# Kernel optimization log

Hardware: AMD Instinct MI355X
Metric: run time of the kernel (lower is better)

Reference implementation:

```python
"""Hybrid flow-matching backbone: DEPTH DeepNorm post-norm layers over an un-noised context prefix and a latent grid.

Each layer (same weights for context and latent tokens):
  adaLN-modulated stream -> one combined input projection whose columns are split between
    (A) bidirectional multi-scale retention (8 heads, chunkwise-recurrent form, 2D axial rotary on latent q/k,
        per-head GroupNorm, swish output gate), and
    (B) a Conformer convolution module (GLU -> centred depthwise conv width 31 -> LayerNorm -> swish),
  concatenated over head groups -> one output projection -> gated residual with DeepNorm alpha -> LayerNorm;
  then an adaLN-modulated squared-ReLU MLP -> gated residual with alpha -> LayerNorm.
Context tokens are modulated by c_ctx and only read context; latent retention scans start from the final
context state of the same direction; the convolution treats context and latent as separate sequences.

Inputs:  x (BATCH, SEQ, D_MODEL), c (BATCH, D_MODEL), ctx (BATCH, CTX_LEN, D_MODEL), c_ctx (D_MODEL,),
         per-layer weights stacked on a leading DEPTH axis.
Output:  latent stream (BATCH, SEQ, D_MODEL).
"""
import jax
import jax.numpy as jnp
from jax import lax

D_MODEL = 1024
BATCH = 2
SEQ = 16384
DEPTH = 4

GRID_W = 64
CTX_LEN = 256
RET_HEADS = 8
RET_DK = 64
RET_DV = 64
QK_WIDTH = RET_HEADS * RET_DK
RET_WIDTH = RET_HEADS * RET_DV
CONV_CH = 512
CONV_WIDTH = 31
MIX_WIDTH = RET_WIDTH + CONV_CH
D_FF = 4 * D_MODEL
CHUNK = 128
ROPE_BASE = 10000.0
LN_EPS = 1e-5
DEEPNORM_ALPHA = (2 * DEPTH) ** 0.25
DEEPNORM_BETA = (8 * DEPTH) ** -0.25
Q_OFF = 0
K_OFF = Q_OFF + QK_WIDTH
V_OFF = K_OFF + QK_WIDTH
G_OFF = V_OFF + RET_WIDTH
A_OFF = G_OFF + RET_WIDTH
B_OFF = A_OFF + CONV_CH
IN_WIDTH = B_OFF + CONV_CH


def layer_norm(x, w, b):
    xf = x.astype(jnp.float32)
    mu = jnp.mean(xf, axis=-1, keepdims=True)
    var = jnp.mean(jnp.square(xf - mu), axis=-1, keepdims=True)
    y = (xf - mu) * lax.rsqrt(var + LN_EPS)
    return (y * w.astype(jnp.float32) + b.astype(jnp.float32)).astype(x.dtype)


def modulate(h, shift, scale):
    return h * (1.0 + scale) + shift


def adaln(cond, w_ada, b_ada):
    return jnp.split(jax.nn.silu(cond) @ w_ada + b_ada, 6, axis=-1)


def rope_tables(n):
    rows = n // GRID_W
    row = jnp.repeat(jnp.arange(rows, dtype=jnp.float32), GRID_W)
    col = jnp.tile(jnp.arange(GRID_W, dtype=jnp.float32), rows)
    n_freq = RET_DK // 4
    inv = ROPE_BASE ** (-jnp.arange(n_freq, dtype=jnp.float32) / n_freq)
    ang = jnp.concatenate([row[:, None] * inv, col[:, None] * inv], axis=-1)
    return jnp.cos(ang), jnp.sin(ang)


def apply_rope(t, cos, sin):
    c = cos.astype(t.dtype)
    s = sin.astype(t.dtype)
    t1 = t[..., 0::2]
    t2 = t[..., 1::2]
    return jnp.stack([t1 * c - t2 * s, t1 * s + t2 * c], axis=-1).reshape(t.shape)


def split_heads(t, d):
    b, n, _ = t.shape
    return t.reshape(b, n, RET_HEADS, d).transpose(0, 2, 1, 3)


def flip_seq(t):
    return t[:, :, ::-1]


def retention_scan(q, k, v, log_gamma, s0):
    """Chunkwise-recurrent retention S_n = gamma S_{n-1} + k_n^T v_n, o_n = q_n S_n, starting from s0.
    q, k (B, H, N, dk); v (B, H, N, dv); log_gamma (H,) negative; s0 (B, H, dk, dv)."""
    b, h, n, _ = q.shape
    dv = v.shape[-1]
    nc = n // CHUNK
    lg = log_gamma.astype(jnp.float32)[:, None]
    idx = jnp.arange(CHUNK, dtype=jnp.float32)
    diff = idx[:, None] - idx[None, :]
    intra = jnp.where(diff >= 0, jnp.exp(lg[:, :, None] * jnp.maximum(diff, 0.0)), 0.0)
    q_dec = jnp.exp(lg * (idx + 1.0))
    k_dec = jnp.exp(lg * (CHUNK - 1.0 - idx))
    c_dec = jnp.exp(lg * CHUNK)

    def chunks(t):
        return t.astype(jnp.float32).reshape(b, h, nc, CHUNK, t.shape[-1]).transpose(2, 0, 1, 3, 4)

    def step(s, qkv):
        qc, kc, vc = qkv
        scores = jnp.einsum('bhid,bhjd->bhij', qc, kc) * intra
        o = (jnp.einsum('bhij,bhjv->bhiv', scores, vc)
             + jnp.einsum('bhid,bhdv->bhiv', qc * q_dec[..., None], s))
        s = s * c_dec[..., None] + jnp.einsum('bhjd,bhjv->bhdv', kc * k_dec[..., None], vc)
        return s, o

    s_fin, o = lax.scan(step, s0.astype(jnp.float32), (chunks(q), chunks(k), chunks(v)))
    return o.transpose(1, 2, 0, 3, 4).reshape(b, h, n, dv), s_fin


def final_state(k, v, log_gamma):
    length = k.shape[2]
    lg = log_gamma.astype(jnp.float32)[:, None]
    w = jnp.exp(lg * (length - 1.0 - jnp.arange(length, dtype=jnp.float32)))
    return jnp.einsum('bhjd,bhjv->bhdv', k.astype(jnp.float32) * w[..., None], v.astype(jnp.float32))


def retention_readout(o, g, gn_w, gn_b):
    mu = jnp.mean(o, axis=-1, keepdims=True)
    var = jnp.mean(jnp.square(o - mu), axis=-1, keepdims=True)
    on = (o - mu) * lax.rsqrt(var + LN_EPS)
    b, h, n, dv = on.shape
    on = on.transpose(0, 2, 1, 3).reshape(b, n, h * dv)
    on = (on * gn_w.astype(jnp.float32) + gn_b.astype(jnp.float32)).astype(g.dtype)
    return jax.nn.silu(g) * on


def conformer_conv(a, gate, conv_w, conv_b, ln_w, ln_b):
    u = a * jax.nn.sigmoid(gate)
    u = lax.conv_general_dilated(
        u, conv_w[:, None, :], window_strides=(1,),
        padding=[(CONV_WIDTH // 2, CONV_WIDTH // 2)],
        dimension_numbers=('NWC', 'WIO', 'NWC'),
        feature_group_count=CONV_CH) + conv_b
    return jax.nn.silu(layer_norm(u, ln_w, ln_b))


def mixer_output(o_ret, p, gn_w, gn_b, conv_w, conv_b, cln_w, cln_b, w_out):
    ret = retention_readout(o_ret, p[..., G_OFF:A_OFF], gn_w, gn_b)
    conv = conformer_conv(p[..., A_OFF:B_OFF], p[..., B_OFF:IN_WIDTH], conv_w, conv_b, cln_w, cln_b)
    return jnp.concatenate([ret, conv], axis=-1) @ w_out


def mlp_sublayer(h, shift, scale, gate, w1, w2, ln_w, ln_b):
    y = jnp.square(jax.nn.relu(modulate(h, shift, scale) @ w1)) @ w2
    return layer_norm(DEEPNORM_ALPHA * h + gate * y, ln_w, ln_b)


def setup_inputs(seed: int = 0) -> dict:
    key = jax.random.key(seed)
    ks = jax.random.split(key, 22)
    f32 = jnp.float32

    def nrm(k, shape, s):
        return jax.random.normal(k, shape, f32) * s

    base_rate = jnp.log(-jnp.log1p(-(2.0 ** (-5.0 - jnp.arange(RET_HEADS, dtype=f32)))))
    v_scale = jnp.ones((IN_WIDTH,), f32).at[V_OFF:G_OFF].set(DEEPNORM_BETA)
    return {
        'x': nrm(ks[0], (BATCH, SEQ, D_MODEL), 1.0),
        'c': nrm(ks[1], (BATCH, D_MODEL), 1.0),
        'ctx': nrm(ks[2], (BATCH, CTX_LEN, D_MODEL), 1.0),
        'c_ctx': nrm(ks[3], (D_MODEL,), 1.0),
        'w_ada': nrm(ks[4], (DEPTH, D_MODEL, 6 * D_MODEL), 0.5 * D_MODEL ** -0.5),
        'b_ada': nrm(ks[5], (DEPTH, 6 * D_MODEL), 0.01),
        'w_in': nrm(ks[6], (DEPTH, D_MODEL, IN_WIDTH), D_MODEL ** -0.5) * v_scale,
        'ret_log_rate_fwd': base_rate + nrm(ks[7], (DEPTH, RET_HEADS), 0.1),
        'ret_log_rate_bwd': base_rate + nrm(ks[8], (DEPTH, RET_HEADS), 0.1),
        'ret_gn_w': 1.0 + nrm(ks[9], (DEPTH, RET_WIDTH), 0.02),
        'ret_gn_b': nrm(ks[10], (DEPTH, RET_WIDTH), 0.02),
        'conv_w': nrm(ks[11], (DEPTH, CONV_WIDTH, CONV_CH), CONV_WIDTH ** -0.5),
        'conv_b': nrm(ks[12], (DEPTH, CONV_CH), 0.02),
        'conv_ln_w': 1.0 + nrm(ks[13], (DEPTH, CONV_CH), 0.02),
        'conv_ln_b': nrm(ks[14], (DEPTH, CONV_CH), 0.02),
        'w_out': nrm(ks[15], (DEPTH, MIX_WIDTH, D_MODEL), DEEPNORM_BETA * MIX_WIDTH ** -0.5),
        'ln1_w': 1.0 + nrm(ks[16], (DEPTH, D_MODEL), 0.02),
        'ln1_b': nrm(ks[17], (DEPTH, D_MODEL), 0.02),
        'w_ff1': nrm(ks[18], (DEPTH, D_MODEL, D_FF), D_MODEL ** -0.5),
        'w_ff2': nrm(ks[19], (DEPTH, D_FF, D_MODEL), DEEPNORM_BETA * D_FF ** -0.5),
        'ln2_w': 1.0 + nrm(ks[20], (DEPTH, D_MODEL), 0.02),
        'ln2_b': nrm(ks[21], (DEPTH, D_MODEL), 0.02),
    }


def reference(x, c, ctx, c_ctx, w_ada, b_ada, w_in, ret_log_rate_fwd, ret_log_rate_bwd,
              ret_gn_w, ret_gn_b, conv_w, conv_b, conv_ln_w, conv_ln_b, w_out,
              ln1_w, ln1_b, w_ff1, w_ff2, ln2_w, ln2_b):
    n = x.shape[1]
    cos, sin = rope_tables(n)
    zero_state = jnp.zeros((x.shape[0], RET_HEADS, RET_DK, RET_DV), jnp.float32)

    for l in range(DEPTH):
        last = l == DEPTH - 1
        sh1, sc1, g1, sh2, sc2, g2 = [t[:, None, :] for t in adaln(c, w_ada[l], b_ada[l])]
        csh1, csc1, cg1, csh2, csc2, cg2 = adaln(c_ctx, w_ada[l], b_ada[l])
        lg_f = -jnp.exp(ret_log_rate_fwd[l])
        lg_b = -jnp.exp(ret_log_rate_bwd[l])

        hc = modulate(ctx, csh1, csc1)
        if last:
            pkv = hc @ w_in[l][:, K_OFF:G_OFF]
            kc = split_heads(pkv[..., :QK_WIDTH], RET_DK)
            vc = split_heads(pkv[..., QK_WIDTH:], RET_DV)
            s_f = final_state(kc, vc, lg_f)
            s_b = final_state(flip_seq(kc), flip_seq(vc), lg_b)
        else:
            pc = hc @ w_in[l]
            qc = split_heads(pc[..., Q_OFF:K_OFF], RET_DK)
            kc = split_heads(pc[..., K_OFF:V_OFF], RET_DK) * (RET_DK ** -0.5)
            vc = split_heads(pc[..., V_OFF:G_OFF], RET_DV)
            oc_f, s_f = retention_scan(qc, kc, vc, lg_f, zero_state)
            oc_b, s_b = retention_scan(flip_seq(qc), flip_seq(kc), flip_seq(vc), lg_b, zero_state)
            mix_c = mixer_output(oc_f + flip_seq(oc_b), pc, ret_gn_w[l], ret_gn_b[l],
                                 conv_w[l], conv_b[l], conv_ln_w[l], conv_ln_b[l], w_out[l])

        p = modulate(x, sh1, sc1) @ w_in[l]
        q = apply_rope(split_heads(p[..., Q_OFF:K_OFF], RET_DK), cos, sin)
        k = apply_rope(split_heads(p[..., K_OFF:V_OFF], RET_DK), cos, sin) * (RET_DK ** -0.5)
        v = split_heads(p[..., V_OFF:G_OFF], RET_DV)
        o_f, _ = retention_scan(q, k, v, lg_f, s_f)
        o_b, _ = retention_scan(flip_seq(q), flip_seq(k), flip_seq(v), lg_b, s_b)
        mix_x = mixer_output(o_f + flip_seq(o_b), p, ret_gn_w[l], ret_gn_b[l],
                             conv_w[l], conv_b[l], conv_ln_w[l], conv_ln_b[l], w_out[l])
        x = layer_norm(DEEPNORM_ALPHA * x + g1 * mix_x, ln1_w[l], ln1_b[l])
        x = mlp_sublayer(x, sh2, sc2, g2, w_ff1[l], w_ff2[l], ln2_w[l], ln2_b[l])

        if not last:
            ctx = layer_norm(DEEPNORM_ALPHA * ctx + cg1 * mix_c, ln1_w[l], ln1_b[l])
            ctx = mlp_sublayer(ctx, csh2, csc2, cg2, w_ff1[l], w_ff2[l], ln2_w[l], ln2_b[l])

    return x
```

## Files before the change

kernel.hip:

```cpp
#include <hip/hip_runtime.h>
#include <hip/hip_cooperative_groups.h>
#include <cstdio>
namespace cg = cooperative_groups;

#define LAS __attribute__((address_space(3)))
typedef unsigned short bf16_t;
typedef short bf16x8 __attribute__((ext_vector_type(8)));
typedef float f32x4 __attribute__((ext_vector_type(4)));
typedef unsigned u32x4 __attribute__((ext_vector_type(4)));
typedef unsigned u32x2 __attribute__((ext_vector_type(2)));

constexpr int DM = 1024, NLAT = 32768, MTOT = 33280, SEQL = 16384, DEPTH = 4;
constexpr int INW = 3072, DFF = 4096, NRC = 260  ;
constexpr float LN_EPS = 1e-5f;
constexpr float ALPHA = 1.681792830507429f;
constexpr float LOG2E = 1.4426950408889634f;

constexpr size_t OFF_WIN = 0;
constexpr size_t OFF_WOUT = OFF_WIN + (size_t)INW * DM * 2;
constexpr size_t OFF_WFF1 = OFF_WOUT + (size_t)DM * DM * 2;
constexpr size_t OFF_WFF2 = OFF_WFF1 + (size_t)DFF * DM * 2;
constexpr size_t OFF_ADA = OFF_WFF2 + (size_t)DFF * DM * 2;
constexpr size_t OFF_ROPE = OFF_ADA + (size_t)DEPTH * 3 * 6144 * 4;
constexpr size_t OFF_X = OFF_ROPE + 256 * 16 * 8;
constexpr size_t OFF_H = OFF_X + (size_t)MTOT * DM * 4;
constexpr size_t OFF_R = OFF_H + (size_t)MTOT * DM * 2;
constexpr size_t R_QKVG = 0;
constexpr size_t R_U = R_QKVG + (size_t)MTOT * 2048 * 2;
constexpr size_t R_KV = R_U + (size_t)MTOT * 512 * 2;
constexpr size_t R_ST = R_KV + (size_t)2 * NRC * 8 * 4096 * 4;
constexpr size_t R_END = R_ST + (size_t)2 * NRC * 8 * 4096 * 2;
constexpr size_t HM_BYTES = (size_t)MTOT * DFF * 2;
constexpr size_t WS_END = OFF_R + (R_END > HM_BYTES ? R_END : HM_BYTES);
constexpr size_t OFF_CTL = (WS_END + 255) / 256 * 256;
constexpr int XCD_BAR_WORDS_C = 3456;
constexpr size_t CTL_BYTES = (size_t)XCD_BAR_WORDS_C * 4;
constexpr size_t WS_NEED = OFF_CTL + CTL_BYTES;
constexpr int LDS_BYTES = 131072 + 64;

struct Params {
    const float *x, *c, *ctx, *c_ctx, *w_ada, *b_ada, *w_in, *rate_f, *rate_b, *gn_w, *gn_b, *conv_w, *conv_b, *cln_w, *cln_b, *w_out,
        *ln1_w, *ln1_b, *w_ff1, *w_ff2, *ln2_w, *ln2_b;
    float* out;
    unsigned char* ws;
};

__device__ __forceinline__ unsigned f2bf(float f) { unsigned u = __builtin_bit_cast(unsigned, f); return (u + 0x7fffu + ((u >> 16) & 1u)) >> 16; }
__device__ __forceinline__ float bf2f(unsigned b) { return __builtin_bit_cast(float, b << 16); }
__device__ __forceinline__ float bflo(unsigned u) { return __builtin_bit_cast(float, u << 16); }
__device__ __forceinline__ float bfhi(unsigned u) { return __builtin_bit_cast(float, u & 0xffff0000u); }
__device__ __forceinline__ unsigned cvt_pk_bf16(float lo, float hi) { unsigned r; asm volatile("v_cvt_pk_bf16_f32 %0, %1, %2" : "=v"(r) : "v"(lo), "v"(hi)); return r; }
__device__ __forceinline__ int launder_tid() { int t = threadIdx.x; asm volatile("" : "+v"(t)); return t; }
__device__ __forceinline__ int launder_s(int v) { asm volatile("" : "+s"(v)); return v; }
// ... 99 lines not shown
#undef PG8_SA
#undef PG8_SB
#undef PG8_STAGE
#undef PG8_LDA
#undef PG8_LDB
#undef PG8_MMA
#undef PG8_WAIT_V
#undef PG8_WAIT_L
#undef PG8_BAR
#undef PG8_SCHED
}
}

struct EpiInProj {
    static constexpr bool PERM = true;
    bf16_t* QKVG; bf16_t* U; const float* rope; int last;
    __device__ __forceinline__ void operator()(const f32x4 (&acc)[2][2][4][2], const pg8::Unit& u, int wr, int wc, int fr, int fq) const {
        const int row0 = u.pm * 256 + wr * 64 + fr;
        const bool is_ctx = u.pm >= 128;
        if (u.pn < 8) {
            const int colb = u.pn * 256 + wc * 32 + 8 * fq;
            const bool do_rope = (u.pn < 4) && !is_ctx;
            const float kscale = (u.pn >= 2 && u.pn < 4 && !(is_ctx && last)) ? 0.125f : 1.0f;
#pragma unroll
            for (int ai = 0; ai < 2; ++ai)
#pragma unroll
                for (int m = 0; m < 4; ++m) {
                    const int row = row0 + ai * 128 + m * 16;
                    f32x4 cs0 = {1.f, 0.f, 1.f, 0.f}, cs1 = {1.f, 0.f, 1.f, 0.f};
                    if (do_rope) { const int pos = (wc & 1) ? (row & 63) : ((row & (SEQL - 1)) >> 6);
                        const f32x4* rp = (const f32x4*)(rope + (size_t)(pos * 16 + 4 * fq) * 2); cs0 = rp[0]; cs1 = rp[1]; }
                    bf16_t* rowp = QKVG + (size_t)row * 2048 + colb;
#pragma unroll
                    for (int bj = 0; bj < 2; ++bj) {
                        f32x4 v0 = acc[ai][bj][m][0], v1 = acc[ai][bj][m][1];
                        if (do_rope) {
                            f32x4 w0, w1;
                            w0[0] = v0[0] * cs0[0] - v0[1] * cs0[1]; w0[1] = v0[0] * cs0[1] + v0[1] * cs0[0];
                            w0[2] = v0[2] * cs0[2] - v0[3] * cs0[3]; w0[3] = v0[2] * cs0[3] + v0[3] * cs0[2];
                            w1[0] = v1[0] * cs1[0] - v1[1] * cs1[1]; w1[1] = v1[0] * cs1[1] + v1[1] * cs1[0];
                            w1[2] = v1[2] * cs1[2] - v1[3] * cs1[3]; w1[3] = v1[2] * cs1[3] + v1[3] * cs1[2];
                            v0 = w0; v1 = w1;
                        }
                        v0 *= kscale; v1 *= kscale;
                        u32x4 w; w.x = cvt_pk_bf16(v0[0], v0[1]); w.y = cvt_pk_bf16(v0[2], v0[3]); w.z = cvt_pk_bf16(v1[0], v1[1]); w.w = cvt_pk_bf16(v1[2], v1[3]);
                        *(u32x4*)(rowp + bj * 128) = w;
                    }
                }
        } else {
            const int colb = (u.pn - 8) * 128 + wc * 32 + 8 * fq;
#pragma unroll
            for (int ai = 0; ai < 2; ++ai)
#pragma unroll
                for (int m = 0; m < 4; ++m) {
                    const int row = row0 + ai * 128 + m * 16;
                    f32x4 a0 = acc[ai][0][m][0], a1 = acc[ai][0][m][1], g0 = acc[ai][1][m][0], g1 = acc[ai][1][m][1];
#pragma unroll
                    for (int j = 0; j < 4; ++j) { a0[j] *= sigmoidf_(g0[j]); a1[j] *= sigmoidf_(g1[j]); }
                    u32x4 w; w.x = cvt_pk_bf16(a0[0], a0[1]); w.y = cvt_pk_bf16(a0[2], a0[3]); w.z = cvt_pk_bf16(a1[0], a1[1]); w.w = cvt_pk_bf16(a1[2], a1[3]);
                    *(u32x4*)(U + (size_t)row * 512 + colb) = w;
                }
// ... 141 lines not shown
            }
        } else {
            const float* shp = ada_l + cond * 6144 + sh_idx * 1024;
#pragma unroll
            for (int i = 0; i < 4; ++i) {
                ((f32x4*)(X + (size_t)row * DM))[lane + 64 * i] = v[i];
                const f32x4 sh = ((const f32x4*)shp)[lane + 64 * i], scl = ((const f32x4*)(shp + 1024))[lane + 64 * i];
                const f32x4 h = v[i] * (scl + 1.0f) + sh;
                u32x2 w; w.x = cvt_pk_bf16(h[0], h[1]); w.y = cvt_pk_bf16(h[2], h[3]);
                ((u32x2*)(H + (size_t)row * DM))[lane + 64 * i] = w;
            }
        }
    }
}

__device__ __forceinline__ void phase_localkv(const Params& p, int l, unsigned char* lds_g) {
    const int bid_ = launder_s(blockIdx.x);
    bf16_t* Kf = (bf16_t*)lds_g; bf16_t* Kb = Kf + 64 * 136; bf16_t* Vt = Kb + 64 * 136;
    const int tid = launder_tid(), wave = tid >> 6, lane = tid & 63, fr = lane & 15, fq = lane >> 4;
    const bf16_t* QKVG = (const bf16_t*)(p.ws + OFF_R + R_QKVG);
    float* KV = (float*)(p.ws + OFF_R + R_KV);
    for (int item = bid_; item < NRC * 8; item += gridDim.x) {
        const int rc = item >> 3, h = item & 7;
        const float lf2 = -__expf(p.rate_f[l * 8 + h]) * LOG2E, lb2 = -__expf(p.rate_b[l * 8 + h]) * LOG2E;
        { const int j = tid >> 2, part = tid & 3;
          const bf16_t* kp = QKVG + (size_t)(rc * 128 + j) * 2048 + 512 + h * 64 + part * 16;
          const u32x4 k0 = *(const u32x4*)kp, k1 = *(const u32x4*)(kp + 8), v0 = *(const u32x4*)(kp + 512), v1 = *(const u32x4*)(kp + 520);
          const float wf = exp2f(lf2 * (float)(127 - j)), wb = exp2f(lb2 * (float)j);
          const unsigned kk[8] = {k0.x, k0.y, k0.z, k0.w, k1.x, k1.y, k1.z, k1.w};
          const unsigned vv[8] = {v0.x, v0.y, v0.z, v0.w, v1.x, v1.y, v1.z, v1.w};
#pragma unroll
          for (int e = 0; e < 8; ++e) {
              const float klo = bflo(kk[e]), khi = bfhi(kk[e]);
              const int d0 = part * 16 + 2 * e;
              Kf[d0 * 136 + j] = (bf16_t)f2bf(klo * wf); Kf[(d0 + 1) * 136 + j] = (bf16_t)f2bf(khi * wf);
              Kb[d0 * 136 + j] = (bf16_t)f2bf(klo * wb); Kb[(d0 + 1) * 136 + j] = (bf16_t)f2bf(khi * wb);
              Vt[d0 * 136 + j] = (bf16_t)(vv[e] & 0xffffu); Vt[(d0 + 1) * 136 + j] = (bf16_t)(vv[e] >> 16);
          } }
        __syncthreads();
        { const int dir = wave >> 2, vt = wave & 3;
          const bf16_t* Kd = dir ? Kb : Kf;
          bf16x8 a[4];
#pragma unroll
          for (int ks = 0; ks < 4; ++ks) a[ks] = *(const bf16x8*)(Vt + (vt * 16 + fr) * 136 + ks * 32 + fq * 8);
          float* KVp = KV + ((size_t)(dir * NRC + rc) * 8 + h) * 4096;
#pragma unroll
          for (int dt = 0; dt < 4; ++dt) {
              f32x4 acc = {0.f, 0.f, 0.f, 0.f};
#pragma unroll
              for (int ks = 0; ks < 4; ++ks) { const bf16x8 b = *(const bf16x8*)(Kd + (dt * 16 + fr) * 136 + ks * 32 + fq * 8); acc = __builtin_amdgcn_mfma_f32_16x16x32_bf16(a[ks], b, acc, 0, 0, 0); }
#pragma unroll
              for (int r = 0; r < 4; ++r) KVp[(vt * 16 + fq * 4 + r) * 64 + dt * 16 + fr] = acc[r];
          } }
        __syncthreads();
    }
}

__device__ __forceinline__ void phase_scan(const Params& p, int l) {
    const float* __restrict__ KV = (const float*)(p.ws + OFF_R + R_KV);
    bf16_t* __restrict__ ST = (bf16_t*)(p.ws + OFF_R + R_ST);
    for (int g = launder_s(blockIdx.x) * 512 + launder_tid(); g < 131072; g += gridDim.x * 512) {
        const int e = g & 4095, h = (g >> 12) & 7, b = (g >> 15) & 1, dir = g >> 16;
        const float lg = -__expf(dir ? p.rate_b[l * 8 + h] : p.rate_f[l * 8 + h]);
        const float decay = __expf(lg * 128.0f);
        float s = 0.f;
        float cur[13], nxt[13];
#define SCAN_IDX(step) ((((size_t)(dir * NRC + ((step) < 2 ? (256 + 2 * b + (dir ? 1 - (step) : (step))) : (128 * b + (dir ? 127 - ((step) - 2) : ((step) - 2))))) * 8 + h) << 12) + e)
#pragma unroll
        for (int i = 0; i < 13; ++i) cur[i] = KV[SCAN_IDX(i)];
        for (int bt = 0; bt < 10; ++bt) {
            if (bt < 9) {
#pragma unroll
                for (int i = 0; i < 13; ++i) nxt[i] = KV[SCAN_IDX((bt + 1) * 13 + i)];
            }
#pragma unroll
            for (int i = 0; i < 13; ++i) { ST[SCAN_IDX(bt * 13 + i)] = (bf16_t)f2bf(s); s = decay * s + cur[i]; }
#pragma unroll
            for (int i = 0; i < 13; ++i) cur[i] = nxt[i];
        }
#undef SCAN_IDX
    }
}

__device__ __forceinline__ void phase_retout(const Params& p, int l, int nitems, unsigned char* lds_g) {
    const int bid_ = launder_s(blockIdx.x);
    bf16_t* Qs = (bf16_t*)lds_g;
    bf16_t* Ks = Qs + 128 * 72;
    bf16_t* Vt = Ks + 128 * 72;
    bf16_t* Ps = Vt + 64 * 136;
    bf16_t* Sf = Ps + 128 * 136;
    bf16_t* Sb = Sf + 64 * 72;
    const int tid = launder_tid(), wave = tid >> 6, lane = tid & 63, fr = lane & 15, fq = lane >> 4;
    const bf16_t* QKVG = (const bf16_t*)(p.ws + OFF_R + R_QKVG);
    const bf16_t* ST = (const bf16_t*)(p.ws + OFF_R + R_ST);
    bf16_t* MIX = (bf16_t*)(p.ws + OFF_H);
    for (int item = bid_; item < nitems; item += gridDim.x) {
        const int rc = item >> 3, h = item & 7;
        const float lf2 = -__expf(p.rate_f[l * 8 + h]) * LOG2E, lb2 = -__expf(p.rate_b[l * 8 + h]) * LOG2E;
        { const int j = tid >> 2, part = tid & 3;
          const bf16_t* qp = QKVG + (size_t)(rc * 128 + j) * 2048 + h * 64 + part * 16;
          const u32x4 q0 = *(const u32x4*)qp, q1 = *(const u32x4*)(qp + 8), k0 = *(const u32x4*)(qp + 512), k1 = *(const u32x4*)(qp + 520);
          const u32x4 v0 = *(const u32x4*)(qp + 1024), v1 = *(const u32x4*)(qp + 1032);
          *(u32x4*)(Qs + j * 72 + part * 16) = q0; *(u32x4*)(Qs + j * 72 + part * 16 + 8) = q1;
          *(u32x4*)(Ks + j * 72 + part * 16) = k0; *(u32x4*)(Ks + j * 72 + part * 16 + 8) = k1;
          const unsigned vv[8] = {v0.x, v0.y, v0.z, v0.w, v1.x, v1.y, v1.z, v1.w};
#pragma unroll
          for (int e = 0; e < 8; ++e) { const int d0 = part * 16 + 2 * e; Vt[d0 * 136 + j] = (bf16_t)(vv[e] & 0xffffu); Vt[(d0 + 1) * 136 + j] = (bf16_t)(vv[e] >> 16); }
          const size_t so = ((size_t)rc * 8 + h) * 4096 + (size_t)tid * 8;
          const u32x4 sf = *(const u32x4*)(ST + so), sb = *(const u32x4*)(ST + (size_t)NRC * 8 * 4096 + so);
          *(u32x4*)(Sf + (tid >> 3) * 72 + (tid & 7) * 8) = sf; *(u32x4*)(Sb + (tid >> 3) * 72 + (tid & 7) * 8) = sb; }
        __syncthreads();
        const int i0 = wave * 16;
        bf16x8 qa[2];
#pragma unroll
        for (int ks = 0; ks < 2; ++ks) qa[ks] = *(const bf16x8*)(Qs + (i0 + fr) * 72 + ks * 32 + fq * 8);
#pragma unroll
        for (int jt = 0; jt < 8; ++jt) {
            f32x4 acc = {0.f, 0.f, 0.f, 0.f};
#pragma unroll
            for (int ks = 0; ks < 2; ++ks) { const bf16x8 kb = *(const bf16x8*)(Ks + (jt * 16 + fr) * 72 + ks * 32 + fq * 8); acc = __builtin_amdgcn_mfma_f32_16x16x32_bf16(qa[ks], kb, acc, 0, 0, 0); }
            const int j = jt * 16 + fr;
#pragma unroll
            for (int r = 0; r < 4; ++r) { const int i = i0 + fq * 4 + r; const int diff = i - j;
                const float mk = diff > 0 ? exp2f(lf2 * (float)diff) : (diff < 0 ? exp2f(lb2 * (float)(-diff)) : 2.0f);
                Ps[i * 136 + j] = (bf16_t)f2bf(acc[r] * mk); }
        }
        __syncthreads();
        bf16x8 pa[4];
#pragma unroll
        for (int ks = 0; ks < 4; ++ks) pa[ks] = *(const bf16x8*)(Ps + (i0 + fr) * 136 + ks * 32 + fq * 8);
        float o[4][4];
        float qdf[4], qdb[4];
#pragma unroll
        for (int r = 0; r < 4; ++r) { const int i = i0 + fq * 4 + r; qdf[r] = exp2f(lf2 * (float)(i + 1)); qdb[r] = exp2f(lb2 * (float)(128 - i)); }
#pragma unroll
        for (int vt = 0; vt < 4; ++vt) {
            f32x4 ao = {0.f, 0.f, 0.f, 0.f}, af = {0.f, 0.f, 0.f, 0.f}, ab = {0.f, 0.f, 0.f, 0.f};
#pragma unroll
            for (int ks = 0; ks < 4; ++ks) { const bf16x8 vb = *(const bf16x8*)(Vt + (vt * 16 + fr) * 136 + ks * 32 + fq * 8); ao = __builtin_amdgcn_mfma_f32_16x16x32_bf16(pa[ks], vb, ao, 0, 0, 0); }
#pragma unroll
            for (int ks = 0; ks < 2; ++ks) { const bf16x8 s1 = *(const bf16x8*)(Sf + (vt * 16 + fr) * 72 + ks * 32 + fq * 8); af = __builtin_amdgcn_mfma_f32_16x16x32_bf16(qa[ks], s1, af, 0, 0, 0);
                                             const bf16x8 s2 = *(const bf16x8*)(Sb + (vt * 16 + fr) * 72 + ks * 32 + fq * 8); ab = __builtin_amdgcn_mfma_f32_16x16x32_bf16(qa[ks], s2, ab, 0, 0, 0); }
#pragma unroll
            for (int r = 0; r < 4; ++r) o[vt][r] = ao[r] + qdf[r] * af[r] + qdb[r] * ab[r];
        }
#pragma unroll
        for (int r = 0; r < 4; ++r) {
            float s = o[0][r] + o[1][r] + o[2][r] + o[3][r];
            s += __shfl_xor(s, 1); s += __shfl_xor(s, 2); s += __shfl_xor(s, 4); s += __shfl_xor(s, 8);
            const float mean = s * (1.0f / 64.0f);
            float q = 0.f;
#pragma unroll
            for (int vt = 0; vt < 4; ++vt) { o[vt][r] -= mean; q += o[vt][r] * o[vt][r]; }
            q += __shfl_xor(q, 1); q += __shfl_xor(q, 2); q += __shfl_xor(q, 4); q += __shfl_xor(q, 8);
            const float rstd = rsqrtf(q * (1.0f / 64.0f) + LN_EPS);
            const int row = rc * 128 + i0 + fq * 4 + r;
#pragma unroll
            for (int vt = 0; vt < 4; ++vt) {
                const int col = h * 64 + vt * 16 + fr;
                float y = o[vt][r] * rstd * p.gn_w[l * 512 + col] + p.gn_b[l * 512 + col];
                y = bf2f(f2bf(y));
                const float g = bf2f((unsigned)QKVG[(size_t)row * 2048 + 1536 + col]);
                MIX[(size_t)row * DM + col] = (bf16_t)f2bf(g * sigmoidf_(g) * y);
            }
        }
        __syncthreads();
    }
}

__device__ __forceinline__ void phase_conv(const Params& p, int l, int nitems, unsigned char* lds_g) {
    const int bid_ = launder_s(blockIdx.x);
    float* tile = (float*)lds_g;
    float* stat = tile + 32 * 512;
    const int tid = launder_tid(), wave = tid >> 6, lane = tid & 63;
    const bf16_t* U = (const bf16_t*)(p.ws + OFF_R + R_U);
    bf16_t* MIX = (bf16_t*)(p.ws + OFF_H);
    float w[31];
#pragma unroll
    for (int k = 0; k < 31; ++k) w[k] = p.conv_w[((size_t)l * 31 + k) * 512 + tid];
    const float cb = p.conv_b[l * 512 + tid], lw = p.cln_w[l * 512 + tid], lb = p.cln_b[l * 512 + tid];
    for (int item = bid_; item < nitems; item += gridDim.x) {
        const int t0 = item * 32;
        int lo, hi;
        if (t0 < NLAT) { lo = t0 & ~(SEQL - 1); hi = lo + SEQL; } else { lo = NLAT + ((t0 - NLAT) & ~255); hi = lo + 256; }
        float acc[32];
#pragma unroll
        for (int t = 0; t < 32; ++t) acc[t] = cb;
#pragma unroll
        for (int r = 0; r < 62; ++r) {
            const int row = t0 - 15 + r;
            float val = 0.f;
            if (row >= lo && row < hi) val = bf2f((unsigned)U[(size_t)row * 512 + tid]);
#pragma unroll
            for (int t = 0; t < 32; ++t) { const int k = r - t; if (k >= 0 && k <= 30) acc[t] += val * w[k]; }
        }
#pragma unroll
        for (int t = 0; t < 32; ++t) tile[t * 512 + tid] = acc[t];
        __syncthreads();
#pragma unroll
        for (int tt = 0; tt < 4; ++tt) {
            const int t = wave * 4 + tt;
            float v[8]; float s = 0.f;
#pragma unroll
            for (int i = 0; i < 8; ++i) { v[i] = tile[t * 512 + lane + 64 * i]; s += v[i]; }
#pragma unroll
            for (int o = 32; o >= 1; o >>= 1) s += __shfl_xor(s, o);
            const float mean = s * (1.0f / 512.0f);
            float q = 0.f;
#pragma unroll
            for (int i = 0; i < 8; ++i) { const float d = v[i] - mean; q += d * d; }
// ... 65 lines not shown
        } else {
            XB_SPIN(xb_ld(&bar[XB_XGEN(b.x)]) == gen, bar);
            __builtin_amdgcn_fence(__ATOMIC_ACQUIRE, "agent");
            asm volatile("s_waitcnt vmcnt(0)" ::: "memory");
        }
    }
    __syncthreads();
}

#ifndef REP_G
#define REP_G 1
#endif
#ifndef REP_N
#define REP_N 1
#endif
#ifndef REP_S
#define REP_S 1
#endif
#define GSYNC() do { for (int r_ = 0; r_ < REP_S; ++r_) xcd_barrier(xbar); } while (0)
__global__ void __launch_bounds__(512, 2) fwd_megakernel(Params p) {
    extern __shared__ __attribute__((aligned(16))) unsigned char lds[];
    cg::grid_group grid = cg::this_grid();
    LAS unsigned char* ldsl = (LAS unsigned char*)lds;
    const int G = gridDim.x;
    if (threadIdx.x < 16) ((volatile LAS unsigned*)(ldsl + 131072))[threadIdx.x] = 0u;
    __syncthreads();
    const XcdBarrier xbar = xcd_barrier_post((unsigned*)(p.ws + OFF_CTL), (volatile LAS unsigned*)(ldsl + 131072));
    float* X = (float*)(p.ws + OFF_X);
    bf16_t* H = (bf16_t*)(p.ws + OFF_H);
    const float* ADA = (const float*)(p.ws + OFF_ADA);
    bf16_t* WIN = (bf16_t*)(p.ws + OFF_WIN); bf16_t* WOUT = (bf16_t*)(p.ws + OFF_WOUT); bf16_t* WFF1 = (bf16_t*)(p.ws + OFF_WFF1); bf16_t* WFF2 = (bf16_t*)(p.ws + OFF_WFF2);
    bf16_t* QKVG = (bf16_t*)(p.ws + OFF_R + R_QKVG); bf16_t* U = (bf16_t*)(p.ws + OFF_R + R_U); bf16_t* HM = (bf16_t*)(p.ws + OFF_R);

    phase_adaln_rope(p, lds);
    convert_weights(p, 0, lds);
    grid.sync();
    row_pass(p, MTOT, nullptr, nullptr, ADA, 0, true, false);
    GSYNC();

    for (int l = 0; l < DEPTH; ++l) {
        const bool last = (l == DEPTH - 1);
        const int Ml = last ? NLAT : MTOT;
        const float* ada_l = ADA + (size_t)l * 3 * 6144;
        for (int r_ = 0; r_ < REP_G; ++r_) {
            pg8::Gemm g{H, WIN, MTOT, INW, DM}; pg8::StaticOrder S; S.init(MTOT, INW, G, launder_s(blockIdx.x));
            EpiInProj E{QKVG, U, (const float*)(p.ws + OFF_ROPE), last ? 1 : 0};
            pg8::gemm_phase<EpiInProj>(ldsl, g, S, E);
        }
        GSYNC();
        for (int r_ = 0; r_ < REP_N; ++r_) { phase_localkv(p, l, lds);
        phase_conv(p, l, Ml / 32, lds); }
        GSYNC();
        for (int r_ = 0; r_ < REP_N; ++r_) phase_scan(p, l);
        GSYNC();
        for (int r_ = 0; r_ < REP_N; ++r_) phase_retout(p, l, (Ml / 128) * 8, lds);
        GSYNC();
        {
            pg8::Gemm g{H, WOUT, Ml, DM, DM}; pg8::StaticOrder S; S.init(Ml, DM, G, launder_s(blockIdx.x));
            EpiRes E{X, ada_l + 2 * 1024};
            pg8::gemm_phase<EpiRes>(ldsl, g, S, E);
        }
        GSYNC();
        row_pass(p, Ml, p.ln1_w + l * DM, p.ln1_b + l * DM, ada_l, 3, false, false);
        GSYNC();
        for (int r_ = 0; r_ < REP_G; ++r_) {
            pg8::Gemm g{H, WFF1, Ml, DFF, DM}; pg8::StaticOrder S; S.init(Ml, DFF, G, launder_s(blockIdx.x));
            EpiFF1 E{HM};
            pg8::gemm_phase<EpiFF1>(ldsl, g, S, E);
        }
        GSYNC();
// ... 40 lines not shown
```

Measured before the change: 6.012 ms.

## Split QKVG into per-section buffers with pre-transposed K/V, double-buffer retention output

```diff
diff --git a/kernel.hip b/kernel.hip
--- a/kernel.hip
+++ b/kernel.hip
@@ -1,6 +1,7 @@
 #include <hip/hip_runtime.h>
 #include <hip/hip_cooperative_groups.h>
 #include <cstdio>
+#include <utility>
 namespace cg = cooperative_groups;
 
 #define LAS __attribute__((address_space(3)))
@@ -25,8 +26,9 @@
 constexpr size_t OFF_X = OFF_ROPE + 256 * 16 * 8;
 constexpr size_t OFF_H = OFF_X + (size_t)MTOT * DM * 4;
 constexpr size_t OFF_R = OFF_H + (size_t)MTOT * DM * 2;
-constexpr size_t R_QKVG = 0;
-constexpr size_t R_U = R_QKVG + (size_t)MTOT * 2048 * 2;
+constexpr size_t SEC_B = (size_t)MTOT * 512 * 2;
+constexpr size_t R_Q = 0, R_K = SEC_B, R_G = 2 * SEC_B, R_KT = 3 * SEC_B, R_VT = 4 * SEC_B;
+constexpr size_t R_U = 5 * SEC_B;
 constexpr size_t R_KV = R_U + (size_t)MTOT * 512 * 2;
 constexpr size_t R_ST = R_KV + (size_t)2 * NRC * 8 * 4096 * 4;
 constexpr size_t R_END = R_ST + (size_t)2 * NRC * 8 * 4096 * 2;
@@ -36,7 +38,8 @@
 constexpr int XCD_BAR_WORDS_C = 3456;
 constexpr size_t CTL_BYTES = (size_t)XCD_BAR_WORDS_C * 4;
 constexpr size_t WS_NEED = OFF_CTL + CTL_BYTES;
-constexpr int LDS_BYTES = 131072 + 64;
+constexpr int LDS_CTL = 2 * 72704;
+constexpr int LDS_BYTES = LDS_CTL + 64;
 
 struct Params {
     const float *x, *c, *ctx, *c_ctx, *w_ada, *b_ada, *w_in, *rate_f, *rate_b, *gn_w, *gn_b, *conv_w, *conv_b, *cln_w, *cln_b, *w_out,
@@ -166,14 +169,18 @@
 
 struct EpiInProj {
     static constexpr bool PERM = true;
-    bf16_t* QKVG; bf16_t* U; const float* rope; int last;
+    bf16_t *R, *U; const float* rope; int last;
     __device__ __forceinline__ void operator()(const f32x4 (&acc)[2][2][4][2], const pg8::Unit& u, int wr, int wc, int fr, int fq) const {
         const int row0 = u.pm * 256 + wr * 64 + fr;
         const bool is_ctx = u.pm >= 128;
         if (u.pn < 8) {
-            const int colb = u.pn * 256 + wc * 32 + 8 * fq;
-            const bool do_rope = (u.pn < 4) && !is_ctx;
-            const float kscale = (u.pn >= 2 && u.pn < 4 && !(is_ctx && last)) ? 0.125f : 1.0f;
+            const int sect = u.pn >> 1;
+            const int colb = (u.pn & 1) * 256 + wc * 32 + 8 * fq;
+            const bool do_rope = (sect < 2) && !is_ctx;
+            const float kscale = (sect == 1 && !(is_ctx && last)) ? 0.125f : 1.0f;
+            bf16_t* nat = R + (size_t)(sect == 3 ? 2 : sect) * ((size_t)MTOT * 512);
+            bf16_t* tr = R + (size_t)(sect + 2) * ((size_t)MTOT * 512);
+            const bool odd = fr & 1;
 #pragma unroll
             for (int ai = 0; ai < 2; ++ai)
 #pragma unroll
@@ -182,7 +189,6 @@
                     f32x4 cs0 = {1.f, 0.f, 1.f, 0.f}, cs1 = {1.f, 0.f, 1.f, 0.f};
                     if (do_rope) { const int pos = (wc & 1) ? (row & 63) : ((row & (SEQL - 1)) >> 6);
                         const f32x4* rp = (const f32x4*)(rope + (size_t)(pos * 16 + 4 * fq) * 2); cs0 = rp[0]; cs1 = rp[1]; }
-                    bf16_t* rowp = QKVG + (size_t)row * 2048 + colb;
 #pragma unroll
                     for (int bj = 0; bj < 2; ++bj) {
                         f32x4 v0 = acc[ai][bj][m][0], v1 = acc[ai][bj][m][1];
@@ -196,7 +202,17 @@
                         }
                         v0 *= kscale; v1 *= kscale;
                         u32x4 w; w.x = cvt_pk_bf16(v0[0], v0[1]); w.y = cvt_pk_bf16(v0[2], v0[3]); w.z = cvt_pk_bf16(v1[0], v1[1]); w.w = cvt_pk_bf16(v1[2], v1[3]);
-                        *(u32x4*)(rowp + bj * 128) = w;
+                        const int c = colb + bj * 128;
+                        if (sect != 2) *(u32x4*)(nat + (size_t)row * 512 + c) = w;
+                        if (sect == 1 || sect == 2) {
+                            const unsigned send0 = odd ? w.x : w.z, send1 = odd ? w.y : w.w, keep0 = odd ? w.z : w.x, keep1 = odd ? w.w : w.y;
+                            const unsigned recv0 = (unsigned)__builtin_amdgcn_mov_dpp((int)send0, 0xB1, 0xF, 0xF, true), recv1 = (unsigned)__builtin_amdgcn_mov_dpp((int)send1, 0xB1, 0xF, 0xF, true);
+                            const unsigned lo0 = odd ? recv0 : keep0, hi0 = odd ? keep0 : recv0, lo1 = odd ? recv1 : keep1, hi1 = odd ? keep1 : recv1;
+                            const unsigned o0 = (lo0 & 0xffffu) | (hi0 << 16), o1 = (lo0 >> 16) | (hi0 & 0xffff0000u), o2 = (lo1 & 0xffffu) | (hi1 << 16), o3 = (lo1 >> 16) | (hi1 & 0xffff0000u);
+                            const int h = c >> 6, d = (c & 63) + (odd ? 4 : 0);
+                            bf16_t* tp = tr + ((size_t)((row >> 7) * 8 + h) * 64 + d) * 128 + (row & 126);
+                            *(unsigned*)(tp) = o0; *(unsigned*)(tp + 128) = o1; *(unsigned*)(tp + 256) = o2; *(unsigned*)(tp + 384) = o3;
+                        }
                     }
                 }
         } else {
@@ -368,45 +384,42 @@
     }
 }
 
-__device__ __forceinline__ void phase_localkv(const Params& p, int l, unsigned char* lds_g) {
+__device__ __forceinline__ void phase_localkv(const Params& p, int l) {
     const int bid_ = launder_s(blockIdx.x);
-    bf16_t* Kf = (bf16_t*)lds_g; bf16_t* Kb = Kf + 64 * 136; bf16_t* Vt = Kb + 64 * 136;
     const int tid = launder_tid(), wave = tid >> 6, lane = tid & 63, fr = lane & 15, fq = lane >> 4;
-    const bf16_t* QKVG = (const bf16_t*)(p.ws + OFF_R + R_QKVG);
+    const bf16_t* KT = (const bf16_t*)(p.ws + OFF_R + R_KT);
+    const bf16_t* VT = (const bf16_t*)(p.ws + OFF_R + R_VT);
     float* KV = (float*)(p.ws + OFF_R + R_KV);
+    const int dir = wave >> 2, vt = wave & 3;
     for (int item = bid_; item < NRC * 8; item += gridDim.x) {
         const int rc = item >> 3, h = item & 7;
-        const float lf2 = -__expf(p.rate_f[l * 8 + h]) * LOG2E, lb2 = -__expf(p.rate_b[l * 8 + h]) * LOG2E;
-        { const int j = tid >> 2, part = tid & 3;
-          const bf16_t* kp = QKVG + (size_t)(rc * 128 + j) * 2048 + 512 + h * 64 + part * 16;
-          const u32x4 k0 = *(const u32x4*)kp, k1 = *(const u32x4*)(kp + 8), v0 = *(const u32x4*)(kp + 512), v1 = *(const u32x4*)(kp + 520);
-          const float wf = exp2f(lf2 * (float)(127 - j)), wb = exp2f(lb2 * (float)j);
-          const unsigned kk[8] = {k0.x, k0.y, k0.z, k0.w, k1.x, k1.y, k1.z, k1.w};
-          const unsigned vv[8] = {v0.x, v0.y, v0.z, v0.w, v1.x, v1.y, v1.z, v1.w};
-#pragma unroll
-          for (int e = 0; e < 8; ++e) {
-              const float klo = bflo(kk[e]), khi = bfhi(kk[e]);
-              const int d0 = part * 16 + 2 * e;
-              Kf[d0 * 136 + j] = (bf16_t)f2bf(klo * wf); Kf[(d0 + 1) * 136 + j] = (bf16_t)f2bf(khi * wf);
-              Kb[d0 * 136 + j] = (bf16_t)f2bf(klo * wb); Kb[(d0 + 1) * 136 + j] = (bf16_t)f2bf(khi * wb);
-              Vt[d0 * 136 + j] = (bf16_t)(vv[e] & 0xffffu); Vt[(d0 + 1) * 136 + j] = (bf16_t)(vv[e] >> 16);
-          } }
-        __syncthreads();
-        { const int dir = wave >> 2, vt = wave & 3;
-          const bf16_t* Kd = dir ? Kb : Kf;
-          bf16x8 a[4];
-#pragma unroll
-          for (int ks = 0; ks < 4; ++ks) a[ks] = *(const bf16x8*)(Vt + (vt * 16 + fr) * 136 + ks * 32 + fq * 8);
-          float* KVp = KV + ((size_t)(dir * NRC + rc) * 8 + h) * 4096;
-#pragma unroll
-          for (int dt = 0; dt < 4; ++dt) {
-              f32x4 acc = {0.f, 0.f, 0.f, 0.f};
-#pragma unroll
-              for (int ks = 0; ks < 4; ++ks) { const bf16x8 b = *(const bf16x8*)(Kd + (dt * 16 + fr) * 136 + ks * 32 + fq * 8); acc = __builtin_amdgcn_mfma_f32_16x16x32_bf16(a[ks], b, acc, 0, 0, 0); }
-#pragma unroll
-              for (int r = 0; r < 4; ++r) KVp[(vt * 16 + fq * 4 + r) * 64 + dt * 16 + fr] = acc[r];
-          } }
-        __syncthreads();
+        const float l2 = -__expf(dir ? p.rate_b[l * 8 + h] : p.rate_f[l * 8 + h]) * LOG2E;
+        const bf16_t* vp = VT + ((size_t)item * 64 + vt * 16 + fr) * 128 + fq * 8;
+        const bf16_t* kp = KT + ((size_t)item * 64 + fr) * 128 + fq * 8;
+        bf16x8 vb[4];
+#pragma unroll
+        for (int ks = 0; ks < 4; ++ks) {
+            const u32x4 raw = *(const u32x4*)(vp + ks * 32);
+            const unsigned rr[4] = {raw.x, raw.y, raw.z, raw.w};
+            u32x4 o;
+            unsigned oo[4];
+#pragma unroll
+            for (int e = 0; e < 4; ++e) {
+                const int j0 = ks * 32 + fq * 8 + 2 * e;
+                const float w0 = exp2f(l2 * (float)(dir ? j0 : 127 - j0)), w1 = exp2f(l2 * (float)(dir ? j0 + 1 : 126 - j0));
+                oo[e] = cvt_pk_bf16(bflo(rr[e]) * w0, bfhi(rr[e]) * w1);
+            }
+            o.x = oo[0]; o.y = oo[1]; o.z = oo[2]; o.w = oo[3];
+            vb[ks] = __builtin_bit_cast(bf16x8, o);
+        }
+        float* KVp = KV + ((size_t)(dir * NRC + rc) * 8 + h) * 4096 + (vt * 16 + fr) * 64 + fq * 4;
+#pragma unroll
+        for (int dt = 0; dt < 4; ++dt) {
+            f32x4 acc = {0.f, 0.f, 0.f, 0.f};
+#pragma unroll
+            for (int ks = 0; ks < 4; ++ks) { const bf16x8 ka = *(const bf16x8*)(kp + (size_t)dt * 16 * 128 + ks * 32); acc = __builtin_amdgcn_mfma_f32_16x16x32_bf16(ka, vb[ks], acc, 0, 0, 0); }
+            *(f32x4*)(KVp + dt * 16) = acc;
+        }
     }
 }
 
@@ -436,92 +449,120 @@
     }
 }
 
+constexpr int RO_Q = 0, RO_K = 18432, RO_VT = 36864, RO_SF = 54272, RO_SB = 63488, RO_BUF = 72704;
 __device__ __forceinline__ void phase_retout(const Params& p, int l, int nitems, unsigned char* lds_g) {
     const int bid_ = launder_s(blockIdx.x);
-    bf16_t* Qs = (bf16_t*)lds_g;
-    bf16_t* Ks = Qs + 128 * 72;
-    bf16_t* Vt = Ks + 128 * 72;
-    bf16_t* Ps = Vt + 64 * 136;
-    bf16_t* Sf = Ps + 128 * 136;
-    bf16_t* Sb = Sf + 64 * 72;
     const int tid = launder_tid(), wave = tid >> 6, lane = tid & 63, fr = lane & 15, fq = lane >> 4;
-    const bf16_t* QKVG = (const bf16_t*)(p.ws + OFF_R + R_QKVG);
+    const bf16_t* Qb = (const bf16_t*)(p.ws + OFF_R + R_Q);
+    const bf16_t* Kb = (const bf16_t*)(p.ws + OFF_R + R_K);
+    const bf16_t* Gb = (const bf16_t*)(p.ws + OFF_R + R_G);
+    const bf16_t* VT = (const bf16_t*)(p.ws + OFF_R + R_VT);
     const bf16_t* ST = (const bf16_t*)(p.ws + OFF_R + R_ST);
     bf16_t* MIX = (bf16_t*)(p.ws + OFF_H);
-    for (int item = bid_; item < nitems; item += gridDim.x) {
+    const int i0 = wave * 16;
+    u32x4 pq0, pq1, pk0, pk1, pv0, pv1, psf, psb;
+#define RO_LOAD(it) do { const int rc_ = (it) >> 3, h_ = (it) & 7; \
+        const bf16_t* q_ = Qb + (size_t)(rc_ * 128 + (tid >> 3)) * 512 + h_ * 64 + (tid & 7) * 8; \
+        pq0 = *(const u32x4*)q_; pq1 = *(const u32x4*)(q_ + 64 * 512); \
+        const bf16_t* k_ = Kb + (size_t)(rc_ * 128 + (tid >> 3)) * 512 + h_ * 64 + (tid & 7) * 8; \
+        pk0 = *(const u32x4*)k_; pk1 = *(const u32x4*)(k_ + 64 * 512); \
+        const bf16_t* v_ = VT + ((size_t)(it) * 64 + (tid >> 4)) * 128 + (tid & 15) * 8; \
+        pv0 = *(const u32x4*)v_; pv1 = *(const u32x4*)(v_ + 32 * 128); \
+        const bf16_t* s_ = ST + (size_t)(it) * 4096 + (size_t)tid * 8; \
+        psf = *(const u32x4*)s_; psb = *(const u32x4*)(s_ + (size_t)NRC * 8 * 4096); } while (0)
+#define RO_STORE(buf) do { unsigned char* b_ = lds_g + (buf) * RO_BUF; \
+        *(u32x4*)(b_ + RO_Q + (tid >> 3) * 144 + (tid & 7) * 16) = pq0; *(u32x4*)(b_ + RO_Q + ((tid >> 3) + 64) * 144 + (tid & 7) * 16) = pq1; \
+        *(u32x4*)(b_ + RO_K + (tid >> 3) * 144 + (tid & 7) * 16) = pk0; *(u32x4*)(b_ + RO_K + ((tid >> 3) + 64) * 144 + (tid & 7) * 16) = pk1; \
+        *(u32x4*)(b_ + RO_VT + (tid >> 4) * 272 + (tid & 15) * 16) = pv0; *(u32x4*)(b_ + RO_VT + ((tid >> 4) + 32) * 272 + (tid & 15) * 16) = pv1; \
+        *(u32x4*)(b_ + RO_SF + (tid >> 3) * 144 + (tid & 7) * 16) = psf; *(u32x4*)(b_ + RO_SB + (tid >> 3) * 144 + (tid & 7) * 16) = psb; } while (0)
+    int item = bid_;
+    if (item < nitems) { RO_LOAD(item); RO_STORE(0); }
+    __syncthreads();
+    int cur = 0;
+    for (; item < nitems; item += gridDim.x) {
+        const int nxt = item + gridDim.x;
+        if (nxt < nitems) RO_LOAD(nxt);
+        const unsigned char* B = lds_g + cur * RO_BUF;
         const int rc = item >> 3, h = item & 7;
         const float lf2 = -__expf(p.rate_f[l * 8 + h]) * LOG2E, lb2 = -__expf(p.rate_b[l * 8 + h]) * LOG2E;
-        { const int j = tid >> 2, part = tid & 3;
-          const bf16_t* qp = QKVG + (size_t)(rc * 128 + j) * 2048 + h * 64 + part * 16;
-          const u32x4 q0 = *(const u32x4*)qp, q1 = *(const u32x4*)(qp + 8), k0 = *(const u32x4*)(qp + 512), k1 = *(const u32x4*)(qp + 520);
-          const u32x4 v0 = *(const u32x4*)(qp + 1024), v1 = *(const u32x4*)(qp + 1032);
-          *(u32x4*)(Qs + j * 72 + part * 16) = q0; *(u32x4*)(Qs + j * 72 + part * 16 + 8) = q1;
-          *(u32x4*)(Ks + j * 72 + part * 16) = k0; *(u32x4*)(Ks + j * 72 + part * 16 + 8) = k1;
-          const unsigned vv[8] = {v0.x, v0.y, v0.z, v0.w, v1.x, v1.y, v1.z, v1.w};
-#pragma unroll
-          for (int e = 0; e < 8; ++e) { const int d0 = part * 16 + 2 * e; Vt[d0 * 136 + j] = (bf16_t)(vv[e] & 0xffffu); Vt[(d0 + 1) * 136 + j] = (bf16_t)(vv[e] >> 16); }
-          const size_t so = ((size_t)rc * 8 + h) * 4096 + (size_t)tid * 8;
-          const u32x4 sf = *(const u32x4*)(ST + so), sb = *(const u32x4*)(ST + (size_t)NRC * 8 * 4096 + so);
-          *(u32x4*)(Sf + (tid >> 3) * 72 + (tid & 7) * 8) = sf; *(u32x4*)(Sb + (tid >> 3) * 72 + (tid & 7) * 8) = sb; }
-        __syncthreads();
-        const int i0 = wave * 16;
-        bf16x8 qa[2];
-#pragma unroll
-        for (int ks = 0; ks < 2; ++ks) qa[ks] = *(const bf16x8*)(Qs + (i0 + fr) * 72 + ks * 32 + fq * 8);
-#pragma unroll
-        for (int jt = 0; jt < 8; ++jt) {
-            f32x4 acc = {0.f, 0.f, 0.f, 0.f};
-#pragma unroll
-            for (int ks = 0; ks < 2; ++ks) { const bf16x8 kb = *(const bf16x8*)(Ks + (jt * 16 + fr) * 72 + ks * 32 + fq * 8); acc = __builtin_amdgcn_mfma_f32_16x16x32_bf16(qa[ks], kb, acc, 0, 0, 0); }
-            const int j = jt * 16 + fr;
-#pragma unroll
-            for (int r = 0; r < 4; ++r) { const int i = i0 + fq * 4 + r; const int diff = i - j;
-                const float mk = diff > 0 ? exp2f(lf2 * (float)diff) : (diff < 0 ? exp2f(lb2 * (float)(-diff)) : 2.0f);
-                Ps[i * 136 + j] = (bf16_t)f2bf(acc[r] * mk); }
-        }
-        __syncthreads();
-        bf16x8 pa[4];
-#pragma unroll
-        for (int ks = 0; ks < 4; ++ks) pa[ks] = *(const bf16x8*)(Ps + (i0 + fr) * 136 + ks * 32 + fq * 8);
+        const int i = i0 + fr;
+        bf16x8 qb[2];
+        qb[0] = *(const bf16x8*)(B + RO_Q + i * 144 + fq * 16); qb[1] = *(const bf16x8*)(B + RO_Q + i * 144 + 64 + fq * 16);
+        const int jrow = 8 * (fr >> 2) + (fr & 3);
+        bf16x8 pb[4];
+#pragma unroll
+        for (int s2 = 0; s2 < 4; ++s2) {
+            f32x4 sa[2];
+#pragma unroll
+            for (int t2 = 0; t2 < 2; ++t2) {
+                f32x4 acc = {0.f, 0.f, 0.f, 0.f};
+                const unsigned char* kr = B + RO_K + (32 * s2 + jrow + 4 * t2) * 144 + fq * 16;
+#pragma unroll
+                for (int ks = 0; ks < 2; ++ks) { const bf16x8 ka = *(const bf16x8*)(kr + ks * 64); acc = __builtin_amdgcn_mfma_f32_16x16x32_bf16(ka, qb[ks], acc, 0, 0, 0); }
+#pragma unroll
+                for (int r = 0; r < 4; ++r) { const int j = 32 * s2 + 8 * fq + 4 * t2 + r; const int diff = i - j;
+                    const float mk = diff > 0 ? exp2f(lf2 * (float)diff) : (diff < 0 ? exp2f(lb2 * (float)(-diff)) : 2.0f);
+                    acc[r] *= mk; }
+                sa[t2] = acc;
+            }
+            u32x4 o; o.x = cvt_pk_bf16(sa[0][0], sa[0][1]); o.y = cvt_pk_bf16(sa[0][2], sa[0][3]); o.z = cvt_pk_bf16(sa[1][0], sa[1][1]); o.w = cvt_pk_bf16(sa[1][2], sa[1][3]);
+            pb[s2] = __builtin_bit_cast(bf16x8, o);
+        }
+        const float qdf = exp2f(lf2 * (float)(i + 1)), qdb = exp2f(lb2 * (float)(128 - i));
         float o[4][4];
-        float qdf[4], qdb[4];
-#pragma unroll
-        for (int r = 0; r < 4; ++r) { const int i = i0 + fq * 4 + r; qdf[r] = exp2f(lf2 * (float)(i + 1)); qdb[r] = exp2f(lb2 * (float)(128 - i)); }
 #pragma unroll
         for (int vt = 0; vt < 4; ++vt) {
             f32x4 ao = {0.f, 0.f, 0.f, 0.f}, af = {0.f, 0.f, 0.f, 0.f}, ab = {0.f, 0.f, 0.f, 0.f};
 #pragma unroll
-            for (int ks = 0; ks < 4; ++ks) { const bf16x8 vb = *(const bf16x8*)(Vt + (vt * 16 + fr) * 136 + ks * 32 + fq * 8); ao = __builtin_amdgcn_mfma_f32_16x16x32_bf16(pa[ks], vb, ao, 0, 0, 0); }
-#pragma unroll
-            for (int ks = 0; ks < 2; ++ks) { const bf16x8 s1 = *(const bf16x8*)(Sf + (vt * 16 + fr) * 72 + ks * 32 + fq * 8); af = __builtin_amdgcn_mfma_f32_16x16x32_bf16(qa[ks], s1, af, 0, 0, 0);
-                                             const bf16x8 s2 = *(const bf16x8*)(Sb + (vt * 16 + fr) * 72 + ks * 32 + fq * 8); ab = __builtin_amdgcn_mfma_f32_16x16x32_bf16(qa[ks], s2, ab, 0, 0, 0); }
-#pragma unroll
-            for (int r = 0; r < 4; ++r) o[vt][r] = ao[r] + qdf[r] * af[r] + qdb[r] * ab[r];
-        }
-#pragma unroll
-        for (int r = 0; r < 4; ++r) {
-            float s = o[0][r] + o[1][r] + o[2][r] + o[3][r];
-            s += __shfl_xor(s, 1); s += __shfl_xor(s, 2); s += __shfl_xor(s, 4); s += __shfl_xor(s, 8);
-            const float mean = s * (1.0f / 64.0f);
-            float q = 0.f;
-#pragma unroll
-            for (int vt = 0; vt < 4; ++vt) { o[vt][r] -= mean; q += o[vt][r] * o[vt][r]; }
-            q += __shfl_xor(q, 1); q += __shfl_xor(q, 2); q += __shfl_xor(q, 4); q += __shfl_xor(q, 8);
-            const float rstd = rsqrtf(q * (1.0f / 64.0f) + LN_EPS);
-            const int row = rc * 128 + i0 + fq * 4 + r;
-#pragma unroll
-            for (int vt = 0; vt < 4; ++vt) {
-                const int col = h * 64 + vt * 16 + fr;
-                float y = o[vt][r] * rstd * p.gn_w[l * 512 + col] + p.gn_b[l * 512 + col];
-                y = bf2f(f2bf(y));
-                const float g = bf2f((unsigned)QKVG[(size_t)row * 2048 + 1536 + col]);
-                MIX[(size_t)row * DM + col] = (bf16_t)f2bf(g * sigmoidf_(g) * y);
+            for (int s2 = 0; s2 < 4; ++s2) { const bf16x8 va = *(const bf16x8*)(B + RO_VT + (vt * 16 + fr) * 272 + s2 * 64 + fq * 16); ao = __builtin_amdgcn_mfma_f32_16x16x32_bf16(va, pb[s2], ao, 0, 0, 0); }
+#pragma unroll
+            for (int ks = 0; ks < 2; ++ks) {
+                const bf16x8 s1 = *(const bf16x8*)(B + RO_SF + (vt * 16 + fr) * 144 + ks * 64 + fq * 16), s2v = *(const bf16x8*)(B + RO_SB + (vt * 16 + fr) * 144 + ks * 64 + fq * 16);
+                af = __builtin_amdgcn_mfma_f32_16x16x32_bf16(s1, qb[ks], af, 0, 0, 0);
+                ab = __builtin_amdgcn_mfma_f32_16x16x32_bf16(s2v, qb[ks], ab, 0, 0, 0);
             }
-        }
+#pragma unroll
+            for (int r = 0; r < 4; ++r) o[vt][r] = ao[r] + qdf * af[r] + qdb * ab[r];
+        }
+        float sm = 0.f;
+#pragma unroll
+        for (int vt = 0; vt < 4; ++vt)
+#pragma unroll
+            for (int r = 0; r < 4; ++r) sm += o[vt][r];
+        sm += __shfl_xor(sm, 16); sm += __shfl_xor(sm, 32);
+        const float mean = sm * (1.0f / 64.0f);
+        float q = 0.f;
+#pragma unroll
+        for (int vt = 0; vt < 4; ++vt)
+#pragma unroll
+            for (int r = 0; r < 4; ++r) { o[vt][r] -= mean; q += o[vt][r] * o[vt][r]; }
+        q += __shfl_xor(q, 16); q += __shfl_xor(q, 32);
+        const float rstd = rsqrtf(q * (1.0f / 64.0f) + LN_EPS);
+        const size_t row = (size_t)rc * 128 + i;
+#pragma unroll
+        for (int vt = 0; vt < 4; ++vt) {
+            const int col = h * 64 + vt * 16 + fq * 4;
+            const f32x4 gw = *(const f32x4*)(p.gn_w + l * 512 + col), gb = *(const f32x4*)(p.gn_b + l * 512 + col);
+            const u32x2 gg = *(const u32x2*)(Gb + row * 512 + col);
+            const float g0 = bflo(gg.x), g1 = bfhi(gg.x), g2 = bflo(gg.y), g3 = bfhi(gg.y);
+            float y0 = o[vt][0] * rstd * gw[0] + gb[0], y1 = o[vt][1] * rstd * gw[1] + gb[1], y2 = o[vt][2] * rstd * gw[2] + gb[2], y3 = o[vt][3] * rstd * gw[3] + gb[3];
+            y0 = bf2f(f2bf(y0)); y1 = bf2f(f2bf(y1)); y2 = bf2f(f2bf(y2)); y3 = bf2f(f2bf(y3));
+            u32x2 w; w.x = cvt_pk_bf16(g0 * sigmoidf_(g0) * y0, g1 * sigmoidf_(g1) * y1); w.y = cvt_pk_bf16(g2 * sigmoidf_(g2) * y2, g3 * sigmoidf_(g3) * y3);
+            *(u32x2*)(MIX + row * DM + col) = w;
+        }
+        if (nxt < nitems) RO_STORE(cur ^ 1);
         __syncthreads();
-    }
-}
-
+        cur ^= 1;
+    }
+#undef RO_LOAD
+#undef RO_STORE
+}
+
+template <int K> __device__ __forceinline__ void conv_tap(float (&acc)[32], const float (&in)[62], const float wk) {
+#pragma unroll
+    for (int t = 0; t < 32; ++t) acc[t] += in[t + K] * wk;
+}
+template <int... Ks> __device__ __forceinline__ void conv_all(float (&acc)[32], const float (&in)[62], const float (&w)[31], std::integer_sequence<int, Ks...>) { (conv_tap<Ks>(acc, in, w[Ks]), ...); }
 __device__ __forceinline__ void phase_conv(const Params& p, int l, int nitems, unsigned char* lds_g) {
     const int bid_ = launder_s(blockIdx.x);
     float* tile = (float*)lds_g;
@@ -540,14 +581,15 @@
         float acc[32];
 #pragma unroll
         for (int t = 0; t < 32; ++t) acc[t] = cb;
+        float in[62];
 #pragma unroll
         for (int r = 0; r < 62; ++r) {
             const int row = t0 - 15 + r;
-            float val = 0.f;
-            if (row >= lo && row < hi) val = bf2f((unsigned)U[(size_t)row * 512 + tid]);
-#pragma unroll
-            for (int t = 0; t < 32; ++t) { const int k = r - t; if (k >= 0 && k <= 30) acc[t] += val * w[k]; }
-        }
+            const int rowc = row < lo ? lo : (row >= hi ? hi - 1 : row);
+            const float msk = (row >= lo && row < hi) ? 1.0f : 0.0f;
+            in[r] = bf2f((unsigned)U[(size_t)rowc * 512 + tid]) * msk;
+        }
+        conv_all(acc, in, w, std::make_integer_sequence<int, 31>{});
 #pragma unroll
         for (int t = 0; t < 32; ++t) tile[t * 512 + tid] = acc[t];
         __syncthreads();
@@ -643,6 +685,18 @@
 #ifndef REP_N
 #define REP_N 1
 #endif
+#ifndef REP_A
+#define REP_A 1
+#endif
+#ifndef REP_B
+#define REP_B 1
+#endif
+#ifndef REP_C
+#define REP_C 1
+#endif
+#ifndef REP_D
+#define REP_D 1
+#endif
 #ifndef REP_S
 #define REP_S 1
 #endif
@@ -652,14 +706,14 @@
     cg::grid_group grid = cg::this_grid();
     LAS unsigned char* ldsl = (LAS unsigned char*)lds;
     const int G = gridDim.x;
-    if (threadIdx.x < 16) ((volatile LAS unsigned*)(ldsl + 131072))[threadIdx.x] = 0u;
+    if (threadIdx.x < 16) ((volatile LAS unsigned*)(ldsl + LDS_CTL))[threadIdx.x] = 0u;
     __syncthreads();
-    const XcdBarrier xbar = xcd_barrier_post((unsigned*)(p.ws + OFF_CTL), (volatile LAS unsigned*)(ldsl + 131072));
+    const XcdBarrier xbar = xcd_barrier_post((unsigned*)(p.ws + OFF_CTL), (volatile LAS unsigned*)(ldsl + LDS_CTL));
     float* X = (float*)(p.ws + OFF_X);
     bf16_t* H = (bf16_t*)(p.ws + OFF_H);
     const float* ADA = (const float*)(p.ws + OFF_ADA);
     bf16_t* WIN = (bf16_t*)(p.ws + OFF_WIN); bf16_t* WOUT = (bf16_t*)(p.ws + OFF_WOUT); bf16_t* WFF1 = (bf16_t*)(p.ws + OFF_WFF1); bf16_t* WFF2 = (bf16_t*)(p.ws + OFF_WFF2);
-    bf16_t* QKVG = (bf16_t*)(p.ws + OFF_R + R_QKVG); bf16_t* U = (bf16_t*)(p.ws + OFF_R + R_U); bf16_t* HM = (bf16_t*)(p.ws + OFF_R);
+    bf16_t* U = (bf16_t*)(p.ws + OFF_R + R_U); bf16_t* HM = (bf16_t*)(p.ws + OFF_R);
 
     phase_adaln_rope(p, lds);
     convert_weights(p, 0, lds);
@@ -673,16 +727,16 @@
         const float* ada_l = ADA + (size_t)l * 3 * 6144;
         for (int r_ = 0; r_ < REP_G; ++r_) {
             pg8::Gemm g{H, WIN, MTOT, INW, DM}; pg8::StaticOrder S; S.init(MTOT, INW, G, launder_s(blockIdx.x));
-            EpiInProj E{QKVG, U, (const float*)(p.ws + OFF_ROPE), last ? 1 : 0};
+            EpiInProj E{(bf16_t*)(p.ws + OFF_R), U, (const float*)(p.ws + OFF_ROPE), last ? 1 : 0};
             pg8::gemm_phase<EpiInProj>(ldsl, g, S, E);
         }
         GSYNC();
-        for (int r_ = 0; r_ < REP_N; ++r_) { phase_localkv(p, l, lds);
-        phase_conv(p, l, Ml / 32, lds); }
+        for (int r_ = 0; r_ < REP_B; ++r_) phase_localkv(p, l);
+        for (int r_ = 0; r_ < REP_C; ++r_) phase_conv(p, l, Ml / 32, lds);
         GSYNC();
-        for (int r_ = 0; r_ < REP_N; ++r_) phase_scan(p, l);
+        for (int r_ = 0; r_ < REP_D; ++r_) phase_scan(p, l);
         GSYNC();
-        for (int r_ = 0; r_ < REP_N; ++r_) phase_retout(p, l, (Ml / 128) * 8, lds);
+        for (int r_ = 0; r_ < REP_A; ++r_) phase_retout(p, l, (Ml / 128) * 8, lds);
         GSYNC();
         {
             pg8::Gemm g{H, WOUT, Ml, DM, DM}; pg8::StaticOrder S; S.init(Ml, DM, G, launder_s(blockIdx.x));
```

Result: faster. 5.714 ms (-5.0%).
